# Optimization experiments

Hardware: AMD Instinct MI355X
Metric: run time of the kernel (lower is better)

Reference implementation:

```python
"""Two-layer interleaved hybrid backbone for a diffusion / flow-matching generator.

Layer i uses token mixer (i mod 2): 0 = short gated convolution (LFM2 style),
1 = 2-D neighbourhood attention over the latent grid (NATTEN style) with a
learned per-head 2-D relative position bias. Every layer ends with a dense
squared-ReLU MLP. Pre-RMSNorm, adaLN (shift, scale, gate) from SiLU(c) for
latent tokens and SiLU(c_ctx) for context tokens, gated residual adds, final
RMSNorm.

Context tokens form an un-noised prefix that passes through the same layer
weights; context tokens only read context tokens, latent tokens read latent
neighbours plus all context keys in one softmax.

Inputs:
  x      (BATCH, SEQ, D_MODEL)      latent tokens (flattened ROWS x GRID_W grid)
  c      (BATCH, D_MODEL)           per-sample conditioning vector
  ctx    (BATCH, CTX_LEN, D_MODEL)  context token sequence (no grid, no position)
  c_ctx  (D_MODEL,)                 learned constant modulation vector for context
  plus per-layer parameters.
Output:
  (BATCH, SEQ, D_MODEL) latent stream after the final RMSNorm.
"""
import jax, jax.numpy as jnp
from jax import lax

D_MODEL = 1024
BATCH = 16
SEQ = 2048
DEPTH = 2

GRID_W = 64
CTX_LEN = 256
N_MIXERS = 2
N_HEADS = 16
HEAD_DIM = D_MODEL // N_HEADS
WIN_ROWS = 8
WIN_COLS = 16
CONV_WIDTH = 3
MLP_MULT = 4
D_FF = MLP_MULT * D_MODEL
N_CONV_LAYERS = (DEPTH + 1) // 2
N_ATTN_LAYERS = DEPTH // 2
RMS_EPS = 1e-6
NEG_INF = -1e30
ATTN_SCALE = HEAD_DIM ** -0.5


def rmsnorm(x, g):
    xf = x.astype(jnp.float32)
    inv = lax.rsqrt(jnp.mean(xf * xf, axis=-1, keepdims=True) + RMS_EPS)
    return (xf * inv).astype(x.dtype) * g


def ada_terms(cond, w, b):
    m = jax.nn.silu(cond) @ w + b
    return jnp.split(m[..., None, :], 6, axis=-1)


def modulate(h, shift, scale):
    return h * (1.0 + scale) + shift


def squared_relu_mlp(h, w1, w2):
    return jnp.square(jax.nn.relu(h @ w1)) @ w2


def depthwise_conv_centred(u, w):
    pad = CONV_WIDTH // 2
    L = u.shape[1]
    up = jnp.pad(u, ((0, 0), (pad, pad), (0, 0)))
    out = up[:, 0:L] * w[0]
    for j in range(1, CONV_WIDTH):
        out = out + up[:, j:j + L] * w[j]
    return out


def short_conv_mixer(h, w_in, w_conv, w_out):
    b_gate, c_gate, v = jnp.split(h @ w_in, 3, axis=-1)
    return (b_gate * depthwise_conv_centred(c_gate * v, w_conv)) @ w_out


def split_heads(t):
    B, L, _ = t.shape
    return t.reshape(B, L, N_HEADS, HEAD_DIM).transpose(0, 2, 1, 3)


def merge_heads(t):
    B, H, L, dh = t.shape
    return t.transpose(0, 2, 1, 3).reshape(B, L, H * dh)


def dense_ctx_attention(qc, kc, vc):
    s = jnp.einsum('bhqd,bhkd->bhqk', qc, kc).astype(jnp.float32) * ATTN_SCALE
    p = jax.nn.softmax(s, axis=-1).astype(vc.dtype)
    return jnp.einsum('bhqk,bhkd->bhqd', p, vc)


def neighbourhood_latent_attention(q, k, v, kc, vc, rpb):
    B, H, S, dh = q.shape
    rows = S // GRID_W
    kh = min(WIN_ROWS, rows)
    q = q.reshape(B, H, rows, GRID_W, dh) * ATTN_SCALE
    k = k.reshape(B, H, rows, GRID_W, dh)
    v = v.reshape(B, H, rows, GRID_W, dh)

    cols = jnp.arange(GRID_W)
    col_start = jnp.clip(cols - WIN_COLS // 2, 0, GRID_W - WIN_COLS)
    col_mask = (cols[None, :] >= col_start[:, None]) & (cols[None, :] < col_start[:, None] + WIN_COLS)
    dc = jnp.clip(cols[None, :] - cols[:, None] + (WIN_COLS - 1), 0, 2 * WIN_COLS - 2)

    def one_row(r):
        rs = jnp.clip(r - kh // 2, 0, rows - kh)
        q_r = lax.dynamic_index_in_dim(q, r, axis=2, keepdims=False)
        k_rb = lax.dynamic_slice_in_dim(k, rs, kh, axis=2)
        v_rb = lax.dynamic_slice_in_dim(v, rs, kh, axis=2)
        dr = rs + jnp.arange(kh) - r + (WIN_ROWS - 1)
        bias = rpb[:, dr[:, None, None], dc[None, :, :]].transpose(0, 2, 1, 3)
        s_loc = jnp.einsum('bhqd,bhrkd->bhqrk', q_r, k_rb).astype(jnp.float32) + bias.astype(jnp.float32)
        s_loc = jnp.where(col_mask[None, None, :, None, :], s_loc, NEG_INF)
        s_ctx = jnp.einsum('bhqd,bhkd->bhqk', q_r, kc).astype(jnp.float32)
        s_all = jnp.concatenate([s_loc.reshape(B, H, GRID_W, kh * GRID_W), s_ctx], axis=-1)
        p = jax.nn.softmax(s_all, axis=-1).astype(v.dtype)
        p_loc = p[..., :kh * GRID_W].reshape(B, H, GRID_W, kh, GRID_W)
        p_ctx = p[..., kh * GRID_W:]
        return (jnp.einsum('bhqrk,bhrkd->bhqd', p_loc, v_rb)
                + jnp.einsum('bhqk,bhkd->bhqd', p_ctx, vc))

    out = lax.map(one_row, jnp.arange(rows))
    return out.transpose(1, 0, 3, 2, 4).reshape(B, S, H * dh)


def neighbourhood_attention_mixer(h, hc, w_qkv, rpb, w_out, with_ctx_queries):
    D = h.shape[-1]
    q, k, v = [split_heads(t) for t in jnp.split(h @ w_qkv, 3, axis=-1)]
    if with_ctx_queries:
        qc, kc, vc = [split_heads(t) for t in jnp.split(hc @ w_qkv, 3, axis=-1)]
    else:
        kc, vc = [split_heads(t) for t in jnp.split(hc @ w_qkv[:, D:], 2, axis=-1)]
    y = neighbourhood_latent_attention(q, k, v, kc, vc, rpb) @ w_out
    yc = merge_heads(dense_ctx_attention(qc, kc, vc)) @ w_out if with_ctx_queries else None
    return y, yc


def setup_inputs(seed: int = 0) -> dict:
    key = jax.random.key(seed)
    ks = jax.random.split(key, 17)
    D = D_MODEL

    def nrm(k, shape, s):
        return jax.random.normal(k, shape, jnp.float32) * s

    return {
        "x": nrm(ks[0], (BATCH, SEQ, D), 1.0),
        "c": nrm(ks[1], (BATCH, D), 1.0),
        "ctx": nrm(ks[2], (BATCH, CTX_LEN, D), 1.0),
        "c_ctx": nrm(ks[3], (D,), 1.0),
        "norm1_g": 1.0 + nrm(ks[4], (DEPTH, D), 0.02),
        "norm2_g": 1.0 + nrm(ks[5], (DEPTH, D), 0.02),
        "ada_w": nrm(ks[6], (DEPTH, D, 6 * D), D ** -0.5),
        "ada_b": nrm(ks[7], (DEPTH, 6 * D), 0.01),
        "conv_in_w": nrm(ks[8], (N_CONV_LAYERS, D, 3 * D), D ** -0.5),
        "conv_w": nrm(ks[9], (N_CONV_LAYERS, CONV_WIDTH, D), CONV_WIDTH ** -0.5),
        "conv_out_w": nrm(ks[10], (N_CONV_LAYERS, D, D), D ** -0.5),
        "attn_qkv_w": nrm(ks[11], (N_ATTN_LAYERS, D, 3 * D), D ** -0.5),
        "attn_rpb": nrm(ks[12], (N_ATTN_LAYERS, N_HEADS, 2 * WIN_ROWS - 1, 2 * WIN_COLS - 1), 0.1),
        "attn_out_w": nrm(ks[13], (N_ATTN_LAYERS, D, D), D ** -0.5),
        "mlp_w1": nrm(ks[14], (DEPTH, D, D_FF), D ** -0.5),
        "mlp_w2": nrm(ks[15], (DEPTH, D_FF, D), D_FF ** -0.5),
        "final_g": 1.0 + nrm(ks[16], (D,), 0.02),
    }


def reference(x, c, ctx, c_ctx, norm1_g, norm2_g, ada_w, ada_b, conv_in_w, conv_w, conv_out_w,
              attn_qkv_w, attn_rpb, attn_out_w, mlp_w1, mlp_w2, final_g):
    for i in range(DEPTH):
        last = i == DEPTH - 1
        j = i // N_MIXERS
        sh1, sc1, gt1, sh2, sc2, gt2 = ada_terms(c, ada_w[i], ada_b[i])
        csh1, csc1, cgt1, csh2, csc2, cgt2 = ada_terms(c_ctx, ada_w[i], ada_b[i])
        h = modulate(rmsnorm(x, norm1_g[i]), sh1, sc1)
        if i % N_MIXERS == 0:
            y = short_conv_mixer(h, conv_in_w[j], conv_w[j], conv_out_w[j])
            if not last:
                hc = modulate(rmsnorm(ctx, norm1_g[i]), csh1, csc1)
                yc = short_conv_mixer(hc, conv_in_w[j], conv_w[j], conv_out_w[j])
        else:
            hc = modulate(rmsnorm(ctx, norm1_g[i]), csh1, csc1)
            y, yc = neighbourhood_attention_mixer(h, hc, attn_qkv_w[j], attn_rpb[j], attn_out_w[j],
                                                  with_ctx_queries=not last)
        x = x + gt1 * y
        x = x + gt2 * squared_relu_mlp(modulate(rmsnorm(x, norm2_g[i]), sh2, sc2), mlp_w1[i], mlp_w2[i])
        if not last:
            ctx = ctx + cgt1 * yc
            ctx = ctx + cgt2 * squared_relu_mlp(modulate(rmsnorm(ctx, norm2_g[i]), csh2, csc2),
                                                mlp_w1[i], mlp_w2[i])
    return rmsnorm(x, final_g)
```

## Files before the change

kernel.hip:

```cpp
#include <hip/hip_runtime.h>
#include <hip/hip_cooperative_groups.h>
#include <cstdio>
#include <cstdint>
namespace cg = cooperative_groups;

#ifndef MK_N_LAUNCHES
#define MK_N_LAUNCHES 1
#endif

#define LAS __attribute__((address_space(3)))
typedef unsigned short bf16_t;
typedef short bf16x8 __attribute__((ext_vector_type(8)));
typedef float f32x4 __attribute__((ext_vector_type(4)));
typedef unsigned u32x4 __attribute__((ext_vector_type(4)));
typedef unsigned u32x2 __attribute__((ext_vector_type(2)));

constexpr int DM = 1024, NB = 16, SEQ = 2048, CTXL = 256, NH = 16, HD = 64, FF = 4096;
constexpr int MLAT = NB * SEQ;
constexpr int MCTX = NB * CTXL;
constexpr int MALL = MLAT + MCTX;
constexpr float RMS_EPS = 1e-6f;
constexpr float LOG2E = 1.4426950408889634f;
constexpr float QSCALE = 0.125f * LOG2E;

// ... 13 lines not shown
constexpr size_t WS_RSS = 498 * MiB;
constexpr size_t WS_CTL = 498 * MiB + 640 * 1024;
constexpr size_t CTL_BYTES = 16384;
constexpr size_t WS_SHA = 500 * MiB;
constexpr size_t WS_END = 502 * MiB;

constexpr int RING_BYTES = 131072;
constexpr int LDS_BYTES = 147456;
constexpr int MISC_OFF = RING_BYTES + 320;

namespace pg8 {
constexpr int BM = 256, BK = 64, HALF = 128, HTB = HALF * BK * 2, STAGE_BYTES = 8 * HTB, NXCD = 8, WGM = 8;
__host__ __device__ __forceinline__ int lds_byte(int r, int c) { const int st = (r >> 4) * 2 + (c >> 5), rr = r & 15, cc = c & 31, ob = rr * 64 + cc * 2; return st * 1024 + (ob ^ (((ob >> 9) & 1) << 5)); }
__host__ __device__ __forceinline__ void stage_rc(int b, int& R, int& C) { const int st = b / 1024, sb = b % 1024, swz = sb ^ (((sb >> 9) & 1) << 5); R = (st >> 1) * 16 + swz / 64; C = (st & 1) * 32 + (swz % 64) / 2; }
__host__ __device__ __forceinline__ int perm32(int rho) { const int n = rho >> 4, i = rho & 15; return 8 * (i >> 2) + 4 * n + (i & 3); }

struct Unit { int pm, pn; };
struct Gemm { const bf16_t* A; const bf16_t* Bt; int M, N, K; };

struct StaticOrder {
    int nM, nN, nwg, G, c, pm0, lbeg, lend;
    __host__ __device__ void init(int M, int N, int G_, int c_, int pm0_ = 0, int lbeg_ = 0, int lend_ = -1) { nM = M / BM; nN = N / BM; nwg = nM * nN; G = G_; c = c_; pm0 = pm0_; lbeg = lbeg_; lend = lend_ < 0 ? nwg : lend_; }
    __host__ __device__ bool next(int i, Unit& u) const {
        const long L = (long)lbeg + (long)i * G + c; if (L >= lend) return false;
        int wgid = (int)L; { const int q = nwg / NXCD, r = nwg % NXCD, xcd = wgid % NXCD, off = wgid / NXCD; wgid = (xcd < r ? xcd * (q + 1) : r * (q + 1) + (xcd - r) * q) + off; }
        const int nig = WGM * nN, gid = wgid / nig, fm = gid * WGM, gsz = (nM - fm) < WGM ? (nM - fm) : WGM;
        u.pm = pm0 + fm + ((wgid % nig) % gsz); u.pn = (wgid % nig) / gsz; return true;
    }
};

__device__ __forceinline__ unsigned cvt_pk_bf16(float lo, float hi) { unsigned r; asm volatile("v_cvt_pk_bf16_f32 %0, %1, %2" : "=v"(r) : "v"(lo), "v"(hi)); return r; }

__device__ __forceinline__ float xsum16(float x) {
    auto r = __builtin_amdgcn_permlane16_swap(__float_as_uint(x), __float_as_uint(x), false, false);
    x = __uint_as_float(r[0]) + __uint_as_float(r[1]);
    auto q = __builtin_amdgcn_permlane32_swap(__float_as_uint(x), __float_as_uint(x), false, false);
    return __uint_as_float(q[0]) + __uint_as_float(q[1]);
}
struct EpiU {
    int mode;
    bf16_t* O; bf16_t* O2; int ldc; int scale_tiles; float sc;
    const float* rss; const float* shw; int shw_ld;
    const float* inLat; const float* inCtx; const bf16_t* inbLat; const bf16_t* inbCtx; bf16_t* outLat; bf16_t* outCtx; const float* gate;
    float* outf5;
    bf16_t* An; const float* gn; const float* scn; float* rssn;
    __device__ __forceinline__ bool has_aux() const { return (mode <= 1 || mode == 4) && rss != nullptr; }
    __device__ __forceinline__ const float* aux_src(const Unit& u, int wid, int lane) const {
        const int i = (wid & 3) * 64 + lane;
        if (mode == 4) { const float* shp = shw + (size_t)(u.pn < (MLAT / BM) ? (u.pn >> 3) : 16) * shw_ld + 2048; return wid < 4 ? shp + u.pm * BM + i : rss + u.pn * BM + i; }
        return wid < 4 ? rss + u.pm * BM + i : shw + (size_t)(u.pm < (MLAT / BM) ? (u.pm >> 3) : 16) * shw_ld + u.pn * BM + i;
    }
    __device__ __forceinline__ void operator()(const f32x4 (&acc)[2][2][4][2], const Unit& u, int wr, int wc, int fr, int fq, const LAS float* aux) const {
        const int row0 = u.pm * BM + wr * 64 + fr;
        if (mode == 5) {
            if (wr == 0) {
#pragma unroll
                for (int m = 0; m < 2; ++m) { const int row = m * 16 + fr;
                    if (row < 17) {
#pragma unroll
                        for (int bj = 0; bj < 2; ++bj)
#pragma unroll
                            for (int n = 0; n < 2; ++n) *(f32x4*)(outf5 + (size_t)row * ldc + u.pn * BM + bj * HALF + wc * 32 + 8 * fq + 4 * n) = acc[0][bj][m][n]; } }
            }
            return;
        }
        if (mode <= 1) {
            const float s = (u.pn < scale_tiles) ? sc : 1.f;
            const int col0 = u.pn * BM + wc * 32 + 8 * fq;
            f32x4 bv[2][2];
#pragma unroll
            for (int bj = 0; bj < 2; ++bj)
#pragma unroll
                for (int n = 0; n < 2; ++n) bv[bj][n] = rss ? *(const LAS f32x4*)(aux + 256 + wc * 32 + 8 * fq + bj * HALF + 4 * n) : (f32x4){0.f, 0.f, 0.f, 0.f};
#pragma unroll
            for (int ai = 0; ai < 2; ++ai)
#pragma unroll
                for (int m = 0; m < 4; ++m) { const int row = row0 + ai * HALF + m * 16; bf16_t* rowp = O + (size_t)row * ldc + col0;
                    const float rinv = rss ? __builtin_amdgcn_rsqf(aux[wr * 64 + fr + ai * HALF + m * 16] * (1.f / DM) + RMS_EPS) : 1.f;
#pragma unroll
                    for (int bj = 0; bj < 2; ++bj) { f32x4 v0 = acc[ai][bj][m][0] * rinv + bv[bj][0], v1 = acc[ai][bj][m][1] * rinv + bv[bj][1];
                        if (mode == 1) { v0 = __builtin_elementwise_max(v0, (f32x4){0.f, 0.f, 0.f, 0.f}); v1 = __builtin_elementwise_max(v1, (f32x4){0.f, 0.f, 0.f, 0.f}); v0 = v0 * v0; v1 = v1 * v1; }
                        v0 = v0 * s; v1 = v1 * s;
                        u32x4 w; w.x = cvt_pk_bf16(v0[0], v0[1]); w.y = cvt_pk_bf16(v0[2], v0[3]); w.z = cvt_pk_bf16(v1[0], v1[1]); w.w = cvt_pk_bf16(v1[2], v1[3]);
                        if (mode == 1) asm volatile("global_store_dwordx4 %0, %1, off sc1\n\ts_nop 2" :: "v"(rowp + bj * HALF), "v"(w) : "memory");
                        else *(u32x4*)(rowp + bj * HALF) = w; } }
        } else if (mode == 4) {
            const int col0 = u.pn * BM + wc * 32 + 8 * fq;
            f32x4 cinv[2][2];
#pragma unroll
            for (int bj = 0; bj < 2; ++bj)
#pragma unroll
                for (int n = 0; n < 2; ++n) { const f32x4 q = *(const LAS f32x4*)(aux + 256 + wc * 32 + 8 * fq + bj * HALF + 4 * n);
#pragma unroll
                    for (int e = 0; e < 4; ++e) cinv[bj][n][e] = __builtin_amdgcn_rsqf(q[e] * (1.f / DM) + RMS_EPS); }
#pragma unroll
            for (int ai = 0; ai < 2; ++ai)
#pragma unroll
                for (int m = 0; m < 4; ++m) { const int row = row0 + ai * HALF + m * 16; bf16_t* rowp = O + (size_t)row * ldc + col0; const float bias = aux[wr * 64 + fr + ai * HALF + m * 16];
#pragma unroll
                    for (int bj = 0; bj < 2; ++bj) { const f32x4 v0 = acc[ai][bj][m][0] * cinv[bj][0] + bias, v1 = acc[ai][bj][m][1] * cinv[bj][1] + bias;
                        u32x4 w; w.x = cvt_pk_bf16(v0[0], v0[1]); w.y = cvt_pk_bf16(v0[2], v0[3]); w.z = cvt_pk_bf16(v1[0], v1[1]); w.w = cvt_pk_bf16(v1[2], v1[3]);
                        *(u32x4*)(rowp + bj * HALF) = w; } }
        } else if (mode == 2) {
            if (u.pn < 8) {
                const int col0 = u.pn * HALF + wc * 32 + 8 * fq;
#pragma unroll
                for (int ai = 0; ai < 2; ++ai)
#pragma unroll
                    for (int m = 0; m < 4; ++m) { bf16_t* rowp = O + (size_t)(row0 + ai * HALF + m * 16) * 1024 + col0;
                        const f32x4 v0 = acc[ai][0][m][0] * acc[ai][1][m][0], v1 = acc[ai][0][m][1] * acc[ai][1][m][1];
                        u32x4 w; w.x = cvt_pk_bf16(v0[0], v0[1]); w.y = cvt_pk_bf16(v0[2], v0[3]); w.z = cvt_pk_bf16(v1[0], v1[1]); w.w = cvt_pk_bf16(v1[2], v1[3]);
                        *(u32x4*)rowp = w; }
            } else {
                const int col0 = (u.pn - 8) * BM + wc * 32 + 8 * fq;
#pragma unroll
                for (int ai = 0; ai < 2; ++ai)
#pragma unroll
                    for (int m = 0; m < 4; ++m) { bf16_t* rowp = O2 + (size_t)(row0 + ai * HALF + m * 16) * 1024 + col0;
#pragma unroll
                        for (int bj = 0; bj < 2; ++bj) { const f32x4 v0 = acc[ai][bj][m][0], v1 = acc[ai][bj][m][1];
                            u32x4 w; w.x = cvt_pk_bf16(v0[0], v0[1]); w.y = cvt_pk_bf16(v0[2], v0[3]); w.z = cvt_pk_bf16(v1[0], v1[1]); w.w = cvt_pk_bf16(v1[2], v1[3]);
                            *(u32x4*)(rowp + bj * HALF) = w; } }
            }
        } else {
            const bool lat = u.pm < (MLAT / BM);
            const int prow = (lat ? u.pm : u.pm - MLAT / BM) * BM + wr * 64 + fr;
            const float* in = lat ? inLat : inCtx; const bf16_t* inb = lat ? inbLat : inbCtx; bf16_t* out = lat ? outLat : outCtx;
            const int brow = lat ? (u.pm >> 3) : 16;
            const float* gp = gate + (size_t)brow * 6144;
            const int col0 = u.pn * BM + wc * 32 + 8 * fq;
            f32x4 gv[2][2], gm[2][2];
#pragma unroll
            for (int bj = 0; bj < 2; ++bj)
#pragma unroll
                for (int n = 0; n < 2; ++n) { gv[bj][n] = *(const f32x4*)(gp + col0 + bj * HALF + 4 * n);
                    gm[bj][n] = An ? *(const f32x4*)(gn + col0 + bj * HALF + 4 * n) * (*(const f32x4*)(scn + (size_t)brow * 6144 + col0 + bj * HALF + 4 * n) + 1.0f) : (f32x4){0.f, 0.f, 0.f, 0.f}; }
#pragma unroll
            for (int ai = 0; ai < 2; ++ai)
#pragma unroll
                for (int m = 0; m < 4; ++m) { const size_t off = (size_t)(prow + ai * HALF + m * 16) * 1024 + col0; float ss = 0.f;
#pragma unroll
                    for (int bj = 0; bj < 2; ++bj) { f32x4 xo[2];
                        if (in) { xo[0] = *(const f32x4*)(in + off + bj * HALF); xo[1] = *(const f32x4*)(in + off + bj * HALF + 4); }
                        else { const u32x4 xw = *(const u32x4*)(inb + off + bj * HALF);
                            xo[0] = (f32x4){__builtin_bit_cast(float, xw.x << 16), __builtin_bit_cast(float, xw.x & 0xffff0000u), __builtin_bit_cast(float, xw.y << 16), __builtin_bit_cast(float, xw.y & 0xffff0000u)};
                            xo[1] = (f32x4){__builtin_bit_cast(float, xw.z << 16), __builtin_bit_cast(float, xw.z & 0xffff0000u), __builtin_bit_cast(float, xw.w << 16), __builtin_bit_cast(float, xw.w & 0xffff0000u)}; }
#pragma unroll
                        for (int n = 0; n < 2; ++n) { xo[n] = xo[n] + gv[bj][n] * acc[ai][bj][m][n];
                            ss += (xo[n][0] * xo[n][0] + xo[n][1] * xo[n][1]) + (xo[n][2] * xo[n][2] + xo[n][3] * xo[n][3]); }
                        { u32x4 w; w.x = cvt_pk_bf16(xo[0][0], xo[0][1]); w.y = cvt_pk_bf16(xo[0][2], xo[0][3]); w.z = cvt_pk_bf16(xo[1][0], xo[1][1]); w.w = cvt_pk_bf16(xo[1][2], xo[1][3]);
                          *(u32x4*)(out + off + bj * HALF) = w; }
                        if (An) { const f32x4 a0 = xo[0] * gm[bj][0], a1 = xo[1] * gm[bj][1];
                            u32x4 w; w.x = cvt_pk_bf16(a0[0], a0[1]); w.y = cvt_pk_bf16(a0[2], a0[3]); w.z = cvt_pk_bf16(a1[0], a1[1]); w.w = cvt_pk_bf16(a1[2], a1[3]);
                            *(u32x4*)(An + (size_t)(row0 + ai * HALF + m * 16) * 1024 + col0 + bj * HALF) = w; } }
                    if (rssn) { ss = xsum16(ss); if (fq == 0) atomicAdd(rssn + row0 + ai * HALF + m * 16, ss); }
                    if (m == 3) asm volatile("" ::: "memory"); }
        }
    }
};

template <class Epi, class Sched, bool ALIGN_EPI = false, bool SP2 = false>
__device__ __forceinline__ void gemm_phase(LAS unsigned char* lds, const Gemm g, const Sched& S, const Epi& E) {
    int tid = threadIdx.x; asm volatile("" : "+v"(tid));
    const int wid = __builtin_amdgcn_readfirstlane(tid >> 6), lane = tid & 63, wr = wid >> 2, wc = wid & 3, fr = lane & 15, fq = lane >> 4;
    const int K = g.K, nt = K / BK;
    unsigned voffA[2], voffB[2];
#pragma unroll
    for (int i = 0; i < 2; ++i) { int R, C; stage_rc(tid * 16 + i * 8192, R, C); const int Rb = (R & ~31) + perm32(R & 31);
// ... 323 lines not shown
struct VBuf { bf16x8 v[4]; };
constexpr int VT_LD = MALL;
struct KVOff { unsigned k0, v0; };
typedef __amdgpu_buffer_rsrc_t rsrc_t;
__device__ __forceinline__ bf16x8 bload(rsrc_t r, unsigned voff, unsigned soff) { return __builtin_bit_cast(bf16x8, __builtin_amdgcn_raw_buffer_load_b128(r, (int)voff, (int)soff, 0)); }
__device__ __forceinline__ void k_load(KBuf& B, rsrc_t rk, const KVOff& f, int kt) {
    const unsigned sk = (unsigned)kt * 4096u;
    B.k[0][0] = bload(rk, f.k0, sk); B.k[0][1] = bload(rk, f.k0 + 64u, sk);
    B.k[1][0] = bload(rk, f.k0, sk + 16384u); B.k[1][1] = bload(rk, f.k0 + 64u, sk + 16384u);
}
__device__ __forceinline__ void v_load(VBuf& B, rsrc_t rv, const KVOff& f, int kt) {
    const unsigned sv = (unsigned)kt * 2u;
#pragma unroll
    for (int d = 0; d < 4; ++d) B.v[d] = bload(rv, f.v0, sv + (unsigned)d * (16u * VT_LD * 2u));
}
__device__ __forceinline__ float red16_max(float x) {
#if __has_builtin(__builtin_amdgcn_permlane16_swap)
    auto r = __builtin_amdgcn_permlane16_swap(__float_as_uint(x), __float_as_uint(x), false, false);
    x = fmaxf(__uint_as_float(r[0]), __uint_as_float(r[1]));
#else
    x = fmaxf(x, __shfl_xor(x, 16));
#endif
    auto q = __builtin_amdgcn_permlane32_swap(__float_as_uint(x), __float_as_uint(x), false, false);
    return fmaxf(__uint_as_float(q[0]), __uint_as_float(q[1]));
}
__device__ __forceinline__ float red16_sum(float x) {
#if __has_builtin(__builtin_amdgcn_permlane16_swap)
    auto r = __builtin_amdgcn_permlane16_swap(__float_as_uint(x), __float_as_uint(x), false, false);
    x = __uint_as_float(r[0]) + __uint_as_float(r[1]);
#else
    x = x + __shfl_xor(x, 16);
#endif
    auto q = __builtin_amdgcn_permlane32_swap(__float_as_uint(x), __float_as_uint(x), false, false);
    return __uint_as_float(q[0]) + __uint_as_float(q[1]);
}
__device__ __forceinline__ void attn_step(const KBuf& B, const VBuf& V, const bf16x8 (&qf)[2], f32x4 c0, f32x4 c1, float& m, float& l, f32x4 (&o)[4]) {
    f32x4 s0 = __builtin_amdgcn_mfma_f32_16x16x32_bf16(B.k[0][0], qf[0], c0, 0, 0, 0);
    f32x4 s1 = __builtin_amdgcn_mfma_f32_16x16x32_bf16(B.k[1][0], qf[0], c1, 0, 0, 0);
    s0 = __builtin_amdgcn_mfma_f32_16x16x32_bf16(B.k[0][1], qf[1], s0, 0, 0, 0);
    s1 = __builtin_amdgcn_mfma_f32_16x16x32_bf16(B.k[1][1], qf[1], s1, 0, 0, 0);
    float mx = fmaxf(fmaxf(fmaxf(s0[0], s0[1]), fmaxf(s0[2], s0[3])), fmaxf(fmaxf(s1[0], s1[1]), fmaxf(s1[2], s1[3])));
    mx = red16_max(mx);
    const float mn = fmaxf(m, mx);
    const float alpha = __builtin_amdgcn_exp2f(m - mn);
    m = mn;
    f32x4 p0, p1;
#pragma unroll
    for (int e = 0; e < 4; ++e) { p0[e] = __builtin_amdgcn_exp2f(s0[e] - mn); p1[e] = __builtin_amdgcn_exp2f(s1[e] - mn); }
    l = l * alpha + ((p0[0] + p0[1]) + (p0[2] + p0[3])) + ((p1[0] + p1[1]) + (p1[2] + p1[3]));
    u32x4 pw; pw.x = pk2(p0[0], p0[1]); pw.y = pk2(p0[2], p0[3]); pw.z = pk2(p1[0], p1[1]); pw.w = pk2(p1[2], p1[3]);
    const bf16x8 pf = __builtin_bit_cast(bf16x8, pw);
#pragma unroll
    for (int d = 0; d < 4; ++d) { o[d] = o[d] * alpha; o[d] = __builtin_amdgcn_mfma_f32_16x16x32_bf16(V.v[d], pf, o[d], 0, 0, 0); }
}

__device__ __forceinline__ void attn_step2(const KBuf& KA, const VBuf& VA, const KBuf& KB, const VBuf& VB, const bf16x8 (&qf)[2], f32x4 c0, f32x4 c1, float& m, float& l, f32x4 (&o)[4]) {
    const f32x4 z4 = (f32x4){0.f, 0.f, 0.f, 0.f};
    f32x4 a0 = __builtin_amdgcn_mfma_f32_16x16x32_bf16(KA.k[0][0], qf[0], z4, 0, 0, 0);
    f32x4 a1 = __builtin_amdgcn_mfma_f32_16x16x32_bf16(KA.k[1][0], qf[0], z4, 0, 0, 0);
    f32x4 b0 = __builtin_amdgcn_mfma_f32_16x16x32_bf16(KB.k[0][0], qf[0], c0, 0, 0, 0);
    f32x4 b1 = __builtin_amdgcn_mfma_f32_16x16x32_bf16(KB.k[1][0], qf[0], c1, 0, 0, 0);
    a0 = __builtin_amdgcn_mfma_f32_16x16x32_bf16(KA.k[0][1], qf[1], a0, 0, 0, 0);
    a1 = __builtin_amdgcn_mfma_f32_16x16x32_bf16(KA.k[1][1], qf[1], a1, 0, 0, 0);
    b0 = __builtin_amdgcn_mfma_f32_16x16x32_bf16(KB.k[0][1], qf[1], b0, 0, 0, 0);
    b1 = __builtin_amdgcn_mfma_f32_16x16x32_bf16(KB.k[1][1], qf[1], b1, 0, 0, 0);
    float mxa = fmaxf(fmaxf(fmaxf(a0[0], a0[1]), fmaxf(a0[2], a0[3])), fmaxf(fmaxf(a1[0], a1[1]), fmaxf(a1[2], a1[3])));
    float mxb = fmaxf(fmaxf(fmaxf(b0[0], b0[1]), fmaxf(b0[2], b0[3])), fmaxf(fmaxf(b1[0], b1[1]), fmaxf(b1[2], b1[3])));
    const float mx = red16_max(fmaxf(mxa, mxb));
    const float mn = fmaxf(m, mx);
    const float alpha = __builtin_amdgcn_exp2f(m - mn);
    m = mn;
    f32x4 pa0, pa1, pb0, pb1;
#pragma unroll
    for (int e = 0; e < 4; ++e) { pa0[e] = __builtin_amdgcn_exp2f(a0[e] - mn); pa1[e] = __builtin_amdgcn_exp2f(a1[e] - mn); pb0[e] = __builtin_amdgcn_exp2f(b0[e] - mn); pb1[e] = __builtin_amdgcn_exp2f(b1[e] - mn); }
    const f32x4 ps = (pa0 + pa1) + (pb0 + pb1);
    l = l * alpha + ((ps[0] + ps[1]) + (ps[2] + ps[3]));
    u32x4 wa, wb; wa.x = pk2(pa0[0], pa0[1]); wa.y = pk2(pa0[2], pa0[3]); wa.z = pk2(pa1[0], pa1[1]); wa.w = pk2(pa1[2], pa1[3]);
    wb.x = pk2(pb0[0], pb0[1]); wb.y = pk2(pb0[2], pb0[3]); wb.z = pk2(pb1[0], pb1[1]); wb.w = pk2(pb1[2], pb1[3]);
    const bf16x8 pfa = __builtin_bit_cast(bf16x8, wa), pfb = __builtin_bit_cast(bf16x8, wb);
#pragma unroll
    for (int d = 0; d < 4; ++d) { o[d] = o[d] * alpha; o[d] = __builtin_amdgcn_mfma_f32_16x16x32_bf16(VA.v[d], pfa, o[d], 0, 0, 0); o[d] = __builtin_amdgcn_mfma_f32_16x16x32_bf16(VB.v[d], pfb, o[d], 0, 0, 0); }
}

constexpr int TAB_LD = 48, TAB_ROWS = 15;
constexpr int CK_STRIDE = 144, CV_STRIDE = 528, RW_STRIDE = 144;
constexpr int LDS_TAB = 0, LDS_CK = 3072, LDS_CV = LDS_CK + CTXL * CK_STRIDE, LDS_RING = LDS_CV + HD * CV_STRIDE;
constexpr int ROWK_BYTES = 64 * RW_STRIDE, SLOT_BYTES = 2 * ROWK_BYTES, LDS_ATT_END = LDS_RING + 3 * SLOT_BYTES;
static_assert(TAB_ROWS * TAB_LD * 4 <= LDS_CK && LDS_ATT_END <= RING_BYTES, "attention LDS map");
__device__ __forceinline__ int rs_of(int r) { int v = r - 4; return v < 0 ? 0 : (v > 24 ? 24 : v); }
__device__ __forceinline__ void attn_phase(const bf16_t* QK, const bf16_t* VT, bf16_t* O, const float* rpb, LAS unsigned char* lds, int tid, int lane, int wave, int bid, int G) {
    LAS float* tab = (LAS float*)(lds + LDS_TAB);
    const int fr = lane & 15, fq = lane >> 4;
    const int j = wave & 3, rw = wave >> 2;
    const int kc0 = (j == 0) ? 0 : (j == 1) ? 8 : (j == 2) ? 24 : 32;
    unsigned bpk0 = 0u, bpk1 = 0u;
    { const int cq = 16 * j + fr; int cs = cq - 8; cs = cs < 0 ? 0 : (cs > 48 ? 48 : cs);
#pragma unroll
      for (int jj = 0; jj < 8; ++jj) { const int ck = kc0 + 8 * fq + jj; const bool valid = (ck >= cs) && (ck < cs + 16); const unsigned col = valid ? (unsigned)(ck - cq + 15) : 31u;
          if (jj < 4) bpk0 |= col << (8 * jj); else bpk1 |= col << (8 * (jj - 4)); } }
    LAS unsigned char* ckl = lds + LDS_CK + fr * CK_STRIDE + fq * 16;
    LAS unsigned char* cvl = lds + LDS_CV + fr * CV_STRIDE + fq * 16;
    const int klo = LDS_RING + (kc0 + 8 * (fr >> 2) + (fr & 3)) * RW_STRIDE + fq * 16;
    const int vlo = LDS_RING + ROWK_BYTES + fr * RW_STRIDE + (kc0 + 8 * fq) * 2;
    const int st_t = tid >> 3, st_ch = tid & 7;
    const int st_off = st_t * RW_STRIDE + st_ch * 16;
    for (int bh = bid; bh < NB * NH; bh += G) {
        const int b = bh >> 4, h = bh & 15;
        const int ctx_kt0 = MLAT + b * CTXL;
        const bf16_t* ksrc = QK + (size_t)(b * SEQ + st_t) * 2048 + 1024 + h * 64 + st_ch * 8;
        const bf16_t* vsrc = VT + (size_t)(h * 64 + st_t) * VT_LD + b * SEQ + st_ch * 8;
        __syncthreads();
        for (int i = tid; i < TAB_ROWS * TAB_LD; i += 512) { const int col = i % TAB_LD, dr = i / TAB_LD; tab[i] = col < 31 ? rpb[(h * TAB_ROWS + dr) * 31 + col] * LOG2E : -1e30f; }
        for (int p = tid; p < CTXL * 8; p += 512) { const int key = p >> 3, ch = p & 7, c = key >> 5, w = key & 31; const int slot = c * 32 + ((w >> 2) & 1) * 16 + (w >> 3) * 4 + (w & 3);
            *(LAS u32x4*)(lds + LDS_CK + slot * CK_STRIDE + ch * 16) = *(const u32x4*)(QK + (size_t)(ctx_kt0 + key) * 2048 + 1024 + h * 64 + ch * 8); }
        for (int p = tid; p < HD * 32; p += 512) { const int d = p >> 5, ch = p & 31;
            *(LAS u32x4*)(lds + LDS_CV + d * CV_STRIDE + ch * 16) = *(const u32x4*)(VT + (size_t)(h * 64 + d) * VT_LD + ctx_kt0 + ch * 8); }
#pragma unroll
        for (int s0 = 0; s0 < 2; ++s0) {
            *(LAS u32x4*)(lds + LDS_RING + s0 * SLOT_BYTES + st_off) = *(const u32x4*)(ksrc + (size_t)s0 * 64 * 2048);
            *(LAS u32x4*)(lds + LDS_RING + s0 * SLOT_BYTES + ROWK_BYTES + st_off) = *(const u32x4*)(vsrc + s0 * 64); }
        u32x4 kr0, vr0, kr1, vr1, kr2, vr2;
        kr2 = *(const u32x4*)(ksrc + (size_t)2 * 64 * 2048); vr2 = *(const u32x4*)(vsrc + 2 * 64);
        kr0 = *(const u32x4*)(ksrc + (size_t)3 * 64 * 2048); vr0 = *(const u32x4*)(vsrc + 3 * 64);
        kr1 = kr0; vr1 = vr0;
        asm volatile("s_waitcnt lgkmcnt(0)" ::: "memory"); __builtin_amdgcn_s_barrier(); asm volatile("" ::: "memory");
        int gslot = 0;
        int it = 0, sc = 0, n_cur = 8, rs_lo = 0;
        int r_ = rw, rsw_ = 0, tq0_ = b * SEQ + rw * 64 + j * 16;
        int itp = 0, sp = 4, np = 8, prow = 4;
        bf16x8 qf[2], qn[2]; float m = -1e30f, l = 0.f; f32x4 o[4];
        qf[0] = qf[1] = (bf16x8){0, 0, 0, 0, 0, 0, 0, 0};
#pragma unroll
        for (int ks = 0; ks < 2; ++ks) qn[ks] = *(const bf16x8*)(QK + (size_t)(b * SEQ + rw * 64 + j * 16 + fr) * 2048 + h * 64 + ks * 32 + fq * 8);
#pragma unroll
        for (int d = 0; d < 4; ++d) o[d] = (f32x4){0.f, 0.f, 0.f, 0.f};
#define ATT_STEP(KI, VI, KW, VW) do { \
            { const int row_ = itp < 16 ? prow : 0; KI = *(const u32x4*)(ksrc + (size_t)row_ * 64 * 2048); VI = *(const u32x4*)(vsrc + row_ * 64); } \
            ++prow; if (++sp >= np) { sp = 0; ++itp; prow = rs_of(2 * itp); np = 8 + rs_of(2 * itp + 1) - prow; } \
            if (it < 16) { \
                if (sc == 0) { qf[0] = qn[0]; qf[1] = qn[1]; \
                    m = -1e30f; l = 0.f; _Pragma("unroll") for (int d = 0; d < 4; ++d) o[d] = (f32x4){0.f, 0.f, 0.f, 0.f}; } \
                if (sc == n_cur - 2) { const int tqn_ = tq0_ + (it < 15 ? 128 : 0);        \
                    _Pragma("unroll") for (int ks = 0; ks < 2; ++ks) qn[ks] = *(const bf16x8*)(QK + (size_t)(tqn_ + fr) * 2048 + h * 64 + ks * 32 + fq * 8); } \
                const int c_ = rs_lo + sc - rsw_; \
                if (c_ >= 0 && c_ < 8) { \
                    KBuf kc_, kl_; VBuf vc_, vl_; \
                    const LAS unsigned char* cks = ckl + c_ * 32 * CK_STRIDE; const LAS unsigned char* cvs = cvl + c_ * 64; \
                    const LAS unsigned char* lk = lds + klo + gslot * SLOT_BYTES; const LAS unsigned char* lv = lds + vlo + gslot * SLOT_BYTES; \
                    _Pragma("unroll") for (int T = 0; T < 2; ++T) _Pragma("unroll") for (int ks = 0; ks < 2; ++ks) { \
                        kc_.k[T][ks] = *(const LAS bf16x8*)(cks + T * 16 * CK_STRIDE + ks * 64); kl_.k[T][ks] = *(const LAS bf16x8*)(lk + T * 4 * RW_STRIDE + ks * 64); } \
                    _Pragma("unroll") for (int d = 0; d < 4; ++d) { vc_.v[d] = *(const LAS bf16x8*)(cvs + d * 16 * CV_STRIDE); vl_.v[d] = *(const LAS bf16x8*)(lv + d * 16 * RW_STRIDE); } \
                    const int tb_ = (rsw_ - r_ + 7 + c_) * TAB_LD; f32x4 c0_, c1_; \
                    _Pragma("unroll") for (int e = 0; e < 4; ++e) { c0_[e] = tab[tb_ + (int)((bpk0 >> (8 * e)) & 255u)]; c1_[e] = tab[tb_ + (int)((bpk1 >> (8 * e)) & 255u)]; } \
                    attn_step2(kc_, vc_, kl_, vl_, qf, c0_, c1_, m, l, o); } \
                if (sc == n_cur - 1) { \
                    const float lt = red16_sum(l); const float rl = 1.0f / lt; \
                    bf16_t* op = O + (size_t)(tq0_ + fr) * DM + h * 64 + 4 * fq; \
                    _Pragma("unroll") for (int d = 0; d < 4; ++d) { const f32x4 v = o[d] * rl; u32x2 w; w.x = pk2(v[0], v[1]); w.y = pk2(v[2], v[3]); *(u32x2*)(op + d * 16) = w; } } \
                if (++sc >= n_cur) { sc = 0; ++it; rs_lo = rs_of(2 * it); const int rs_hi_ = rs_of(2 * it + 1); n_cur = 8 + rs_hi_ - rs_lo; \
                    r_ = 2 * it + rw; rsw_ = rw ? rs_hi_ : rs_lo; tq0_ = b * SEQ + r_ * 64 + j * 16; } } \
            { int wslot = gslot + 2; wslot = wslot >= 3 ? wslot - 3 : wslot; \
              *(LAS u32x4*)(lds + LDS_RING + wslot * SLOT_BYTES + st_off) = KW; *(LAS u32x4*)(lds + LDS_RING + wslot * SLOT_BYTES + ROWK_BYTES + st_off) = VW; } \
            asm volatile("s_waitcnt lgkmcnt(0)" ::: "memory"); __builtin_amdgcn_s_barrier(); asm volatile("" ::: "memory"); \
            gslot = gslot == 2 ? 0 : gslot + 1; } while (0)
#pragma unroll 1
        for (int g = 0; g < 141; g += 3) {
            ATT_STEP(kr1, vr1, kr2, vr2);
            ATT_STEP(kr2, vr2, kr0, vr0);
            ATT_STEP(kr0, vr0, kr1, vr1);
        }
#undef ATT_STEP
    }
}

#define XB_TMO      128
#define XB_XCNT(j)  (256  + 64 * (j))
#define XB_XSUB(j)  (1280 + 64 * (j))
#define XB_XGEN(j)  (2304 + 64 * (j))
#define XB_TOP      3328
#define XB_TOPGEN   3392
#define XCD_BAR_WORDS 3456
#define XB_SPIN_CAP (1u << 18)

__device__ __forceinline__ unsigned xb_ld(unsigned* p)              { return __hip_atomic_load(p, __ATOMIC_RELAXED, __HIP_MEMORY_SCOPE_AGENT); }
__device__ __forceinline__ unsigned xb_add(unsigned* p, unsigned v) { return __hip_atomic_fetch_add(p, v, __ATOMIC_RELAXED, __HIP_MEMORY_SCOPE_AGENT); }
__device__ __forceinline__ unsigned xb_xcc_id() { return (unsigned)__builtin_amdgcn_s_getreg((3 << 11) | 20) & 0xFu; }
#define XB_SPIN(cond, bar) do { unsigned _sp = 0; while (cond) { __builtin_amdgcn_s_sleep(1); \
    if ((++_sp & 255u) == 0u) { if (xb_ld(&(bar)[XB_TMO])) break; if (_sp > XB_SPIN_CAP) { atomicAdd(&(bar)[XB_TMO], 1u); break; } } } } while (0)

struct XcdBarrier {
    unsigned* bar; unsigned x;
    volatile LAS unsigned* st;
};

__device__ __forceinline__ XcdBarrier xcd_barrier_post(unsigned* bar, volatile LAS unsigned* st) {
    XcdBarrier b; b.bar = bar; b.x = xb_xcc_id(); b.st = st;
    if (threadIdx.x == 0) (void)xb_add(&bar[XB_XCNT(b.x)], 1u);
    return b;
}
__device__ __forceinline__ void xcd_barrier_complete(unsigned* bar, unsigned x, unsigned& nloc, unsigned& nx) {
    const unsigned G = gridDim.x * gridDim.y * gridDim.z;
    unsigned sum, cnt, mine, sp = 0u;
    for (;;) {
        sum = 0u; cnt = 0u; mine = 0u;
#pragma unroll
        for (unsigned j = 0; j < 16; ++j) { const unsigned c = xb_ld(&bar[XB_XCNT(j)]); sum += c; cnt += (c > 0u) ? 1u : 0u; mine = (j == x) ? c : mine; }
        if (sum == G) break;
        __builtin_amdgcn_s_sleep(1);
        if ((++sp & 255u) == 0u) { if (xb_ld(&bar[XB_TMO])) break; if (sp > XB_SPIN_CAP) { atomicAdd(&bar[XB_TMO], 1u); break; } }
    }
    nloc = mine > 0u ? mine : 1u; nx = cnt > 0u ? cnt : 1u;
}

__device__ __forceinline__ void xcd_barrier(const XcdBarrier& b) {
    asm volatile("s_waitcnt vmcnt(0)" ::: "memory");
    __syncthreads();
    if (threadIdx.x == 0) {
        unsigned* bar = b.bar;
        __builtin_amdgcn_s_waitcnt(0);
        unsigned nloc = b.st[0], nx = b.st[1];
        if (nloc == 0u) { xcd_barrier_complete(bar, b.x, nloc, nx); b.st[0] = nloc; b.st[1] = nx; }
        const unsigned old = xb_add(&bar[XB_XSUB(b.x)], 1u);
        const unsigned gen = old / nloc;
        if (old + 1u == (gen + 1u) * nloc) {
            __builtin_amdgcn_fence(__ATOMIC_RELEASE, "agent");
            asm volatile("s_waitcnt vmcnt(0)" ::: "memory");
            const unsigned og = xb_add(&bar[XB_TOP], 1u);
            const unsigned tg = og / nx;
            if (og + 1u == (tg + 1u) * nx) xb_add(&bar[XB_TOPGEN], 1u);
            else XB_SPIN(xb_ld(&bar[XB_TOPGEN]) == tg, bar);
            __builtin_amdgcn_fence(__ATOMIC_ACQUIRE, "agent");
            xb_add(&bar[XB_XGEN(b.x)], 1u);
            asm volatile("s_waitcnt vmcnt(0)" ::: "memory");
        } else {
// ... 15 lines not shown
    unsigned char* ws = args.ws;
    const float* x = args.in[0]; const float* ctx = args.in[2];
    const float* norm1_g = args.in[4]; const float* norm2_g = args.in[5];
    const float* conv_w = args.in[9]; const float* rpb = args.in[12]; const float* final_g = args.in[16];
    float* mod = (float*)(ws + WS_MOD);
    bf16_t* SHA = (bf16_t*)(ws + WS_SHA);
    bf16_t* H = (bf16_t*)(ws + WS_H); bf16_t* H2 = (bf16_t*)(ws + WS_H2); float* rss = (float*)(ws + WS_RSS); float* shw = (float*)(ws + WS_SHW);
    bf16_t* Xctx = (bf16_t*)(ws + WS_XCTX);
    bf16_t* Xlat = (bf16_t*)args.out;
    bf16_t* BIG = (bf16_t*)(ws + WS_BIG);
    bf16_t* U = BIG; bf16_t* Bg = BIG + (size_t)MALL * 1024;
    bf16_t* HID = BIG;
    bf16_t* QK = BIG; bf16_t* VT = BIG + (size_t)MALL * 2048;
    bf16_t* Wcin = (bf16_t*)(ws + WS_WCIN); bf16_t* Wcout = (bf16_t*)(ws + WS_WCOUT); bf16_t* Wqkv = (bf16_t*)(ws + WS_WQKV); bf16_t* Wao = (bf16_t*)(ws + WS_WAO);
    bf16_t* W1 = (bf16_t*)(ws + WS_W1); bf16_t* W2 = (bf16_t*)(ws + WS_W2);

#ifndef PROBE_PH
#define PROBE_PH -1
#endif
#ifndef PROBE_PH2
#define PROBE_PH2 -1
#endif
    if (threadIdx.x < 32) ((volatile LAS unsigned*)(lds + MISC_OFF))[threadIdx.x] = 0u;
    __syncthreads();
    const XcdBarrier xbar = xcd_barrier_post((unsigned*)(ws + WS_CTL), (volatile LAS unsigned*)(lds + MISC_OFF) + 8);
    if (args.ph_lo < 0) grid.sync();
    for (int ph = args.ph_lo; ph < args.ph_hi; ++ph) {
      for (int rep = 0; rep < ((ph == PROBE_PH || ph == PROBE_PH2) ? 2 : 1); ++rep) {
        if (rep) xcd_barrier(xbar);
        int tid = threadIdx.x; asm volatile("" : "+v"(tid));
        const int lane = tid & 63, wave = __builtin_amdgcn_readfirstlane(tid >> 6), gw = bid * 8 + wave;
        int kind = 0;
        bool sync_after = true;
        pg8::Gemm g{nullptr, nullptr, 0, 0, 0}; int cidx = bid;
        pg8::EpiU E{}; E.mode = 0; E.O = nullptr; E.O2 = nullptr; E.ldc = 0; E.scale_tiles = 0; E.sc = 1.f; E.rss = nullptr; E.shw = nullptr; E.shw_ld = 0; E.inLat = nullptr; E.inCtx = nullptr; E.inbLat = nullptr; E.inbCtx = nullptr; E.outLat = nullptr; E.outCtx = nullptr; E.gate = nullptr;
        E.An = nullptr; E.gn = nullptr; E.scn = nullptr; E.rssn = nullptr; E.outf5 = nullptr;
        switch (ph) {
        case 0: p0_phase(args, lds, tid, lane, wave, bid, G); break;
        case 1: norm_phase(x, ctx, MALL, norm1_g, mod, 0, 1, H, nullptr, nullptr, gw, NGW, lane);
                for (int i = bid * 512 + tid; i < 3 * 17 * 1024; i += G * 512) { const int jb = i / (17 * 1024), rr = (i / 1024) % 17, k = i & 1023;
                    const float* shp = mod + (jb == 0 ? 3 * 1024 : jb == 1 ? 17 * 6144 : 17 * 6144 + 3 * 1024) + (size_t)rr * 6144;
                    SHA[(size_t)(jb * 256 + rr) * 1024 + k] = (bf16_t)f2bf(shp[k]); }
                break;
        case 2: kind = 1; g = pg8::Gemm{H, Wcin, MALL, 3072, 1024}; E.mode = 2; E.O = U; E.O2 = Bg; break;
        case 3: convgate_phase(U, Bg, conv_w, H, gw, NGW, lane); break;
        case 4: kind = 1; g = pg8::Gemm{H, Wcout, MALL, 1024, 1024}; E.mode = 3; E.inLat = x; E.inCtx = ctx; E.outLat = Xlat; E.outCtx = Xctx; E.gate = mod + 2 * 1024;
                E.An = H2; E.gn = norm2_g; E.scn = mod + 4 * 1024; E.rssn = rss; break;
        case 5: kind = 1; g = pg8::Gemm{H2, W1, MALL, 4096, 1024}; E.mode = 1; E.O = HID; E.ldc = 4096; E.rss = rss; E.shw = shw; E.shw_ld = 4096; break;
        case 6: case 7:
                kind = 1; g = pg8::Gemm{HID, W2, MLAT, 1024, 4096}; E.mode = 3; E.inbLat = Xlat; E.inbCtx = Xctx; E.outLat = Xlat; E.outCtx = Xctx; E.gate = mod + 5 * 1024;
                E.An = H; E.gn = norm1_g + 1024; E.scn = mod + 17 * 6144 + 1 * 1024; E.rssn = rss + MALL; break;
        case 8: kind = 1; break;
        case 9: attn_phase(QK, VT, H2, rpb, lds, tid, lane, wave, bid, G); break;
        case 10: kind = 1; g = pg8::Gemm{H2, Wao, MLAT, 1024, 1024}; E.mode = 3; E.inbLat = Xlat; E.inbCtx = Xctx; E.outLat = Xlat; E.outCtx = Xctx; E.gate = mod + 17 * 6144 + 2 * 1024;
                E.An = H; E.gn = norm2_g + 1024; E.scn = mod + 17 * 6144 + 4 * 1024; E.rssn = rss + 2 * MALL; break;
        case 11: kind = 1; g = pg8::Gemm{H, W1 + (size_t)4096 * 1024, MLAT, 4096, 1024}; E.mode = 1; E.O = HID; E.ldc = 4096; E.rss = rss + 2 * MALL; E.shw = shw + 17 * 4096 + 17 * 3072; E.shw_ld = 4096; break;
        case 12: kind = 1; g = pg8::Gemm{HID, W2 + (size_t)4096 * 1024, MLAT, 1024, 4096}; E.mode = 3; E.inbLat = Xlat; E.inbCtx = Xctx; E.outLat = H2; E.outCtx = Xctx; E.gate = mod + 17 * 6144 + 5 * 1024;
                E.rssn = rss + 3 * MALL; break;
        case 13: final_phase(H2, rss + 3 * MALL, final_g, args.out, gw, NGW, lane); break;
        default: break;
        }
#ifndef NO_GEMM
        if (kind == 1) {
            const int qk_done = (G > 64) ? ((4 * (G - 64) < 1024) ? 4 * (G - 64) : 1024) : 0;
            const int nsub = (ph == 4) ? 4 : (ph == 8) ? 3 : 1;
            for (int sub = 0; sub < nsub; ++sub) {
                int Gs = G, pm0 = 0, lbeg = 0, lend = -1;
                if (ph == 4 && sub > 0) {
                    const int jb = sub - 1;
                    const int N5 = (jb == 1) ? 3072 : 4096;
                    g = pg8::Gemm{SHA + (size_t)jb * 256 * 1024, jb == 0 ? W1 : jb == 1 ? Wqkv : W1 + (size_t)4096 * 1024, 256, N5, 1024};
                    E.mode = 5; E.ldc = N5; E.outf5 = shw + (jb == 0 ? 0 : jb == 1 ? 17 * 4096 : 17 * 4096 + 17 * 3072); E.rss = nullptr; E.shw = nullptr;
                    cidx = (bid + G - ((G > 112) ? 64 + 16 * jb : 0)) % G;
                }
                const bool qk_role = (ph == 7 && G > 64 && bid >= 64) || (ph == 8 && sub < 2);
                if (ph == 7 && !qk_role) { g.M = MCTX; pm0 = MLAT / 256; Gs = (G > 64) ? 64 : G; cidx = bid; }
                if (qk_role) {
                    g = pg8::Gemm{H, Wqkv, MLAT, 2048, 1024}; E.mode = 0; E.O = QK; E.ldc = 2048; E.scale_tiles = 4; E.sc = QSCALE; E.rss = rss + MALL; E.shw = shw + 17 * 4096; E.shw_ld = 3072;
                    E.An = nullptr; E.rssn = nullptr;
                    if (ph == 7) { Gs = G - 64; cidx = bid - 64; lend = qk_done; }
                    else if (sub == 0) { lbeg = qk_done; }
                    else { g.M = MCTX; pm0 = MLAT / 256; cidx = (bid + G - G / 2) % G; }
                }
                if (ph == 8 && sub == 2) { g = pg8::Gemm{Wqkv + (size_t)2048 * 1024, H, 1024, MALL, 1024}; E.mode = 4; E.O = VT; E.ldc = VT_LD; E.rss = rss + MALL; E.shw = shw + 17 * 4096; E.shw_ld = 3072; cidx = bid; }
                pg8::StaticOrder S; S.init(g.M, g.N, Gs, cidx, pm0, lbeg, lend);
                pg8::gemm_phase<pg8::EpiU, pg8::StaticOrder, true, true>(lds, g, S, E);
            }
        } else
#endif
        {}
      }
        if (ph + 1 < args.ph_hi) xcd_barrier(xbar);
    }
}

extern "C" void kernel_launch(void* const* d_in, const int* in_sizes, int n_in, void* d_out, int out_size, void* d_ws, size_t ws_size, hipStream_t stream) {
    static int grid = 0;
    if (grid == 0) {
        if (n_in != 17 || ws_size < WS_END) { fprintf(stderr, "kernel_launch: unexpected n_in %d / ws_size %zu\n", n_in, ws_size); grid = -1; return; }
        int dev = 0, cus = 0, per_cu = 0;
        hipGetDevice(&dev); hipDeviceGetAttribute(&cus, hipDeviceAttributeMultiprocessorCount, dev);
        if (hipFuncSetAttribute((const void*)fwd_mega, hipFuncAttributeMaxDynamicSharedMemorySize, LDS_BYTES) != hipSuccess) { fprintf(stderr, "kernel_launch: hipFuncSetAttribute failed\n"); grid = -1; return; }
        if (hipOccupancyMaxActiveBlocksPerMultiprocessor(&per_cu, (const void*)fwd_mega, 512, LDS_BYTES) != hipSuccess || per_cu < 1) { fprintf(stderr, "kernel_launch: occupancy query says %d\n", per_cu); per_cu = 1; }
        (void)hipGetLastError();
        grid = cus * (per_cu > 1 ? 1 : per_cu);
        if (grid <= 0) grid = 256;
    }
    if (grid < 0) return;
    if (hipMemsetAsync((char*)d_ws + WS_CTL, 0, CTL_BYTES, stream) != hipSuccess) { fprintf(stderr, "kernel_launch: memset failed\n"); return; }
    Args a{};
    for (int i = 0; i < 17; ++i) a.in[i] = (const float*)d_in[i];
    a.out = (float*)d_out; a.ws = (unsigned char*)d_ws;
#if MK_N_LAUNCHES == 1
    a.ph_lo = 0; a.ph_hi = NPHASE;
    void* kargs[] = {&a};
    hipError_t e = hipLaunchCooperativeKernel((const void*)fwd_mega, dim3(grid), dim3(512), kargs, LDS_BYTES, stream);
    if (e != hipSuccess) fprintf(stderr, "kernel_launch: cooperative launch failed: %s (grid %d)\n", hipGetErrorString(e), grid);
#else
    for (int ph = 0; ph < NPHASE; ++ph) {
        a.ph_lo = ph; a.ph_hi = ph + 1;
        hipLaunchKernelGGL(fwd_mega, dim3(grid), dim3(512), LDS_BYTES, stream, a);
    }
#endif
}
```

Before: 2.152 ms.

## Store V token-major and transpose on LDS read with ds_read_tr16

```diff
diff --git a/kernel.hip b/kernel.hip
--- a/kernel.hip
+++ b/kernel.hip
@@ -119,8 +119,7 @@
                         if (mode == 1) { v0 = __builtin_elementwise_max(v0, (f32x4){0.f, 0.f, 0.f, 0.f}); v1 = __builtin_elementwise_max(v1, (f32x4){0.f, 0.f, 0.f, 0.f}); v0 = v0 * v0; v1 = v1 * v1; }
                         v0 = v0 * s; v1 = v1 * s;
                         u32x4 w; w.x = cvt_pk_bf16(v0[0], v0[1]); w.y = cvt_pk_bf16(v0[2], v0[3]); w.z = cvt_pk_bf16(v1[0], v1[1]); w.w = cvt_pk_bf16(v1[2], v1[3]);
-                        if (mode == 1) asm volatile("global_store_dwordx4 %0, %1, off sc1\n\ts_nop 2" :: "v"(rowp + bj * HALF), "v"(w) : "memory");
-                        else *(u32x4*)(rowp + bj * HALF) = w; } }
+                        *(u32x4*)(rowp + bj * HALF) = w; } }
         } else if (mode == 4) {
             const int col0 = u.pn * BM + wc * 32 + 8 * fq;
             f32x4 cinv[2][2];
@@ -610,9 +609,14 @@
     for (int d = 0; d < 4; ++d) { o[d] = o[d] * alpha; o[d] = __builtin_amdgcn_mfma_f32_16x16x32_bf16(VA.v[d], pfa, o[d], 0, 0, 0); o[d] = __builtin_amdgcn_mfma_f32_16x16x32_bf16(VB.v[d], pfb, o[d], 0, 0, 0); }
 }
 
+typedef short v4i16_t __attribute__((ext_vector_type(4)));
+__device__ __forceinline__ bf16x8 vtr8(const LAS unsigned char* p, int step) {
+    const v4i16_t lo = __builtin_amdgcn_ds_read_tr16_b64_v4i16((LAS v4i16_t*)p), hi = __builtin_amdgcn_ds_read_tr16_b64_v4i16((LAS v4i16_t*)(p + step));
+    return (bf16x8){lo[0], lo[1], lo[2], lo[3], hi[0], hi[1], hi[2], hi[3]};
+}
 constexpr int TAB_LD = 48, TAB_ROWS = 15;
-constexpr int CK_STRIDE = 144, CV_STRIDE = 528, RW_STRIDE = 144;
-constexpr int LDS_TAB = 0, LDS_CK = 3072, LDS_CV = LDS_CK + CTXL * CK_STRIDE, LDS_RING = LDS_CV + HD * CV_STRIDE;
+constexpr int CK_STRIDE = 144, CV_STRIDE = 136, RW_STRIDE = 144, VP = 1024;
+constexpr int LDS_TAB = 0, LDS_CK = 3072, LDS_CV = LDS_CK + CTXL * CK_STRIDE, LDS_RING = LDS_CV + CTXL * CV_STRIDE;
 constexpr int ROWK_BYTES = 64 * RW_STRIDE, SLOT_BYTES = 2 * ROWK_BYTES, LDS_ATT_END = LDS_RING + 3 * SLOT_BYTES;
 static_assert(TAB_ROWS * TAB_LD * 4 <= LDS_CK && LDS_ATT_END <= RING_BYTES, "attention LDS map");
 __device__ __forceinline__ int rs_of(int r) { int v = r - 4; return v < 0 ? 0 : (v > 24 ? 24 : v); }
@@ -627,29 +631,29 @@
       for (int jj = 0; jj < 8; ++jj) { const int ck = kc0 + 8 * fq + jj; const bool valid = (ck >= cs) && (ck < cs + 16); const unsigned col = valid ? (unsigned)(ck - cq + 15) : 31u;
           if (jj < 4) bpk0 |= col << (8 * jj); else bpk1 |= col << (8 * (jj - 4)); } }
     LAS unsigned char* ckl = lds + LDS_CK + fr * CK_STRIDE + fq * 16;
-    LAS unsigned char* cvl = lds + LDS_CV + fr * CV_STRIDE + fq * 16;
+    LAS unsigned char* cvl = lds + LDS_CV + (8 * fq + (fr >> 2)) * CV_STRIDE + (fr & 3) * 8;
     const int klo = LDS_RING + (kc0 + 8 * (fr >> 2) + (fr & 3)) * RW_STRIDE + fq * 16;
-    const int vlo = LDS_RING + ROWK_BYTES + fr * RW_STRIDE + (kc0 + 8 * fq) * 2;
+    const int vlo = LDS_RING + ROWK_BYTES + (kc0 + 8 * fq + (fr >> 2)) * RW_STRIDE + (fr & 3) * 8;
     const int st_t = tid >> 3, st_ch = tid & 7;
     const int st_off = st_t * RW_STRIDE + st_ch * 16;
     for (int bh = bid; bh < NB * NH; bh += G) {
         const int b = bh >> 4, h = bh & 15;
         const int ctx_kt0 = MLAT + b * CTXL;
         const bf16_t* ksrc = QK + (size_t)(b * SEQ + st_t) * 2048 + 1024 + h * 64 + st_ch * 8;
-        const bf16_t* vsrc = VT + (size_t)(h * 64 + st_t) * VT_LD + b * SEQ + st_ch * 8;
+        const bf16_t* vsrc = VT + (size_t)(b * SEQ + st_t) * VP + h * 64 + st_ch * 8;
         __syncthreads();
         for (int i = tid; i < TAB_ROWS * TAB_LD; i += 512) { const int col = i % TAB_LD, dr = i / TAB_LD; tab[i] = col < 31 ? rpb[(h * TAB_ROWS + dr) * 31 + col] * LOG2E : -1e30f; }
         for (int p = tid; p < CTXL * 8; p += 512) { const int key = p >> 3, ch = p & 7, c = key >> 5, w = key & 31; const int slot = c * 32 + ((w >> 2) & 1) * 16 + (w >> 3) * 4 + (w & 3);
             *(LAS u32x4*)(lds + LDS_CK + slot * CK_STRIDE + ch * 16) = *(const u32x4*)(QK + (size_t)(ctx_kt0 + key) * 2048 + 1024 + h * 64 + ch * 8); }
-        for (int p = tid; p < HD * 32; p += 512) { const int d = p >> 5, ch = p & 31;
-            *(LAS u32x4*)(lds + LDS_CV + d * CV_STRIDE + ch * 16) = *(const u32x4*)(VT + (size_t)(h * 64 + d) * VT_LD + ctx_kt0 + ch * 8); }
+        for (int p = tid; p < CTXL * 8; p += 512) { const int key = p >> 3, ch = p & 7; const u32x4 w = *(const u32x4*)(VT + (size_t)(ctx_kt0 + key) * VP + h * 64 + ch * 8);
+            LAS u32x2* dp = (LAS u32x2*)(lds + LDS_CV + key * CV_STRIDE + ch * 16); dp[0] = (u32x2){w.x, w.y}; dp[1] = (u32x2){w.z, w.w}; }
 #pragma unroll
         for (int s0 = 0; s0 < 2; ++s0) {
             *(LAS u32x4*)(lds + LDS_RING + s0 * SLOT_BYTES + st_off) = *(const u32x4*)(ksrc + (size_t)s0 * 64 * 2048);
-            *(LAS u32x4*)(lds + LDS_RING + s0 * SLOT_BYTES + ROWK_BYTES + st_off) = *(const u32x4*)(vsrc + s0 * 64); }
+            *(LAS u32x4*)(lds + LDS_RING + s0 * SLOT_BYTES + ROWK_BYTES + st_off) = *(const u32x4*)(vsrc + (size_t)s0 * 64 * VP); }
         u32x4 kr0, vr0, kr1, vr1, kr2, vr2;
-        kr2 = *(const u32x4*)(ksrc + (size_t)2 * 64 * 2048); vr2 = *(const u32x4*)(vsrc + 2 * 64);
-        kr0 = *(const u32x4*)(ksrc + (size_t)3 * 64 * 2048); vr0 = *(const u32x4*)(vsrc + 3 * 64);
+        kr2 = *(const u32x4*)(ksrc + (size_t)2 * 64 * 2048); vr2 = *(const u32x4*)(vsrc + (size_t)2 * 64 * VP);
+        kr0 = *(const u32x4*)(ksrc + (size_t)3 * 64 * 2048); vr0 = *(const u32x4*)(vsrc + (size_t)3 * 64 * VP);
         kr1 = kr0; vr1 = vr0;
         asm volatile("s_waitcnt lgkmcnt(0)" ::: "memory"); __builtin_amdgcn_s_barrier(); asm volatile("" ::: "memory");
         int gslot = 0;
@@ -663,7 +667,7 @@
 #pragma unroll
         for (int d = 0; d < 4; ++d) o[d] = (f32x4){0.f, 0.f, 0.f, 0.f};
 #define ATT_STEP(KI, VI, KW, VW) do { \
-            { const int row_ = itp < 16 ? prow : 0; KI = *(const u32x4*)(ksrc + (size_t)row_ * 64 * 2048); VI = *(const u32x4*)(vsrc + row_ * 64); } \
+            { const int row_ = itp < 16 ? prow : 0; KI = *(const u32x4*)(ksrc + (size_t)row_ * 64 * 2048); VI = *(const u32x4*)(vsrc + (size_t)row_ * 64 * VP); } \
             ++prow; if (++sp >= np) { sp = 0; ++itp; prow = rs_of(2 * itp); np = 8 + rs_of(2 * itp + 1) - prow; } \
             if (it < 16) { \
                 if (sc == 0) { qf[0] = qn[0]; qf[1] = qn[1]; \
@@ -673,11 +677,11 @@
                 const int c_ = rs_lo + sc - rsw_; \
                 if (c_ >= 0 && c_ < 8) { \
                     KBuf kc_, kl_; VBuf vc_, vl_; \
-                    const LAS unsigned char* cks = ckl + c_ * 32 * CK_STRIDE; const LAS unsigned char* cvs = cvl + c_ * 64; \
+                    const LAS unsigned char* cks = ckl + c_ * 32 * CK_STRIDE; const LAS unsigned char* cvs = cvl + c_ * 32 * CV_STRIDE; \
                     const LAS unsigned char* lk = lds + klo + gslot * SLOT_BYTES; const LAS unsigned char* lv = lds + vlo + gslot * SLOT_BYTES; \
                     _Pragma("unroll") for (int T = 0; T < 2; ++T) _Pragma("unroll") for (int ks = 0; ks < 2; ++ks) { \
                         kc_.k[T][ks] = *(const LAS bf16x8*)(cks + T * 16 * CK_STRIDE + ks * 64); kl_.k[T][ks] = *(const LAS bf16x8*)(lk + T * 4 * RW_STRIDE + ks * 64); } \
-                    _Pragma("unroll") for (int d = 0; d < 4; ++d) { vc_.v[d] = *(const LAS bf16x8*)(cvs + d * 16 * CV_STRIDE); vl_.v[d] = *(const LAS bf16x8*)(lv + d * 16 * RW_STRIDE); } \
+                    _Pragma("unroll") for (int d = 0; d < 4; ++d) { vc_.v[d] = vtr8(cvs + d * 32, 4 * CV_STRIDE); vl_.v[d] = vtr8(lv + d * 32, 4 * RW_STRIDE); } \
                     const int tb_ = (rsw_ - r_ + 7 + c_) * TAB_LD; f32x4 c0_, c1_; \
                     _Pragma("unroll") for (int e = 0; e < 4; ++e) { c0_[e] = tab[tb_ + (int)((bpk0 >> (8 * e)) & 255u)]; c1_[e] = tab[tb_ + (int)((bpk1 >> (8 * e)) & 255u)]; } \
                     attn_step2(kc_, vc_, kl_, vl_, qf, c0_, c1_, m, l, o); } \
@@ -859,7 +863,7 @@
                     else if (sub == 0) { lbeg = qk_done; }
                     else { g.M = MCTX; pm0 = MLAT / 256; cidx = (bid + G - G / 2) % G; }
                 }
-                if (ph == 8 && sub == 2) { g = pg8::Gemm{Wqkv + (size_t)2048 * 1024, H, 1024, MALL, 1024}; E.mode = 4; E.O = VT; E.ldc = VT_LD; E.rss = rss + MALL; E.shw = shw + 17 * 4096; E.shw_ld = 3072; cidx = bid; }
+                if (ph == 8 && sub == 2) { g = pg8::Gemm{H, Wqkv + (size_t)2048 * 1024, MALL, 1024, 1024}; E.mode = 0; E.O = VT; E.ldc = 1024; E.scale_tiles = 0; E.rss = rss + MALL; E.shw = shw + 17 * 4096 + 2048; E.shw_ld = 3072; pm0 = 0; cidx = bid; }
                 pg8::StaticOrder S; S.init(g.M, g.N, Gs, cidx, pm0, lbeg, lend);
                 pg8::gemm_phase<pg8::EpiU, pg8::StaticOrder, true, true>(lds, g, S, E);
             }
```

Result: no change. 2.120 ms (median of 2 runs) (-1.5%).
